# Optimization experiments

Measured on AMD Instinct MI355X. Metric: run time of the kernel, lower is better.

The kernel has to match this reference:

```python
import jax, jax.numpy as jnp
from jax import lax

D_MODEL = 1024
BATCH = 2
SEQ = 8192
DEPTH = 1

HEAD_DIM = 64
N_RWKV_HEADS = 8
RWKV_WIDTH = N_RWKV_HEADS * HEAD_DIM
DECAY_LORA = 64
AAA_LORA = 64
GATE_LORA = 128
GN_EPS = 64e-5
N_Q_HEADS = 8
N_KV_HEADS = 2
Q_PER_KV = N_Q_HEADS // N_KV_HEADS
ATTN_WIDTH = N_Q_HEADS * HEAD_DIM
KV_WIDTH = N_KV_HEADS * HEAD_DIM
WINDOW = 128
BLOCK = 128
RWKV_COLS = 3 * RWKV_WIDTH + DECAY_LORA + AAA_LORA + GATE_LORA
ATTN_COLS = ATTN_WIDTH + 2 * KV_WIDTH
IN_COLS = RWKV_COLS + ATTN_COLS
MIX_WIDTH = RWKV_WIDTH + ATTN_WIDTH
D_FF = 2816
NORM_EPS = 1e-5


def rms_norm(x, g):
    xf = x.astype(jnp.float32)
    y = xf * lax.rsqrt(jnp.mean(xf * xf, axis=-1, keepdims=True) + NORM_EPS)
    return (y * g.astype(jnp.float32)).astype(x.dtype)


def swiglu(x, w_gate, w_up, w_down):
    return (jax.nn.silu(x @ w_gate) * (x @ w_up)) @ w_down


def rwkv7_time_mix(p, shift_mix, w0, w2, a0, a2, g2, k_k, k_a, r_k, ln_w, ln_b):
    f32 = jnp.float32
    B, S, _ = p.shape
    H, N = N_RWKV_HEADS, HEAD_DIM
    p = p.astype(f32)
    p_prev = jnp.pad(p, ((0, 0), (1, 0), (0, 0)))[:, :-1]
    p = p + (p_prev - p) * shift_mix.astype(f32)
    cuts = [RWKV_WIDTH, 2 * RWKV_WIDTH, 3 * RWKV_WIDTH,
            3 * RWKV_WIDTH + DECAY_LORA, 3 * RWKV_WIDTH + DECAY_LORA + AAA_LORA]
    r, k, v, w_lo, a_lo, g_lo = jnp.split(p, cuts, axis=-1)
    w = -jax.nn.softplus(-(w0.astype(f32) + jnp.tanh(w_lo) @ w2.astype(f32))) - 0.5
    a = jax.nn.sigmoid(a0.astype(f32) + a_lo @ a2.astype(f32))
    g = jax.nn.sigmoid(g_lo) @ g2.astype(f32)
    kk = (k * k_k.astype(f32)).reshape(B, S, H, N)
    kk = kk / jnp.maximum(jnp.sqrt(jnp.sum(kk * kk, axis=-1, keepdims=True)), 1e-12)
    k = k * (1.0 + (a - 1.0) * k_a.astype(f32))
    rh, kh, vh, ah = [t.reshape(B, S, H, N) for t in (r, k, v, a)]
    decay = jnp.exp(-jnp.exp(w)).reshape(B, S, H, N)
    bh = kk * ah

    def step(state, inp):
        r_t, w_t, k_t, v_t, kk_t, b_t = inp
        sa = jnp.einsum('bhvk,bhk->bhv', state, -kk_t)
        state = (state * w_t[:, :, None, :] + sa[..., None] * b_t[:, :, None, :]
                 + v_t[..., None] * k_t[:, :, None, :])
        return state, jnp.einsum('bhvk,bhk->bhv', state, r_t)

    seq_first = lambda t: jnp.moveaxis(t, 1, 0)
    s0 = jnp.zeros((B, H, N, N), f32)
    _, o = lax.scan(step, s0, tuple(seq_first(t) for t in (rh, decay, kh, vh, kk, bh)))
    o = jnp.moveaxis(o, 0, 1)
    mu = jnp.mean(o, axis=-1, keepdims=True)
    var = jnp.mean(jnp.square(o - mu), axis=-1, keepdims=True)
    o = ((o - mu) * lax.rsqrt(var + GN_EPS)).reshape(B, S, RWKV_WIDTH)
    o = o * ln_w.astype(f32) + ln_b.astype(f32)
    bonus = jnp.sum(rh * kh * r_k.astype(f32), axis=-1, keepdims=True) * vh
    return (o + bonus.reshape(B, S, RWKV_WIDTH)) * g


def sliding_window_sink_attention(q, k, v, sinks):
    f32 = jnp.float32
    B, S, _ = q.shape
    nb = S // BLOCK
    qb = q.astype(f32).reshape(B, nb, BLOCK, N_KV_HEADS, Q_PER_KV, HEAD_DIM)
    kb = k.astype(f32).reshape(B, nb, BLOCK, N_KV_HEADS, HEAD_DIM)
    vb = v.astype(f32).reshape(B, nb, BLOCK, N_KV_HEADS, HEAD_DIM)

    def with_prev_block(t):
        prev = jnp.pad(t, ((0, 0), (1, 0), (0, 0), (0, 0), (0, 0)))[:, :-1]
        return jnp.concatenate([prev, t], axis=2)

    kb, vb = with_prev_block(kb), with_prev_block(vb)
    scores = jnp.einsum('bnqhgd,bnkhd->bnhgqk', qb, kb) * (HEAD_DIM ** -0.5)
    qi = jnp.arange(BLOCK)[:, None]
    kj = jnp.arange(2 * BLOCK)[None, :]
    dist = qi + BLOCK - kj
    band = (dist >= 0) & (dist < WINDOW)
    valid = band[None] & ((jnp.arange(nb)[:, None, None] > 0) | (kj[None] >= BLOCK))
    scores = jnp.where(valid[None, :, None, None], scores, -jnp.inf)
    sink = jnp.broadcast_to(sinks.astype(f32).reshape(N_KV_HEADS, Q_PER_KV, 1, 1),
                            scores.shape[:-1] + (1,))
    probs = jax.nn.softmax(jnp.concatenate([scores, sink], axis=-1), axis=-1)[..., :-1]
    out = jnp.einsum('bnhgqk,bnkhd->bnqhgd', probs, vb)
    return out.reshape(B, S, ATTN_WIDTH)


def setup_inputs(seed: int = 0) -> dict:
    key = jax.random.key(seed)
    ks = jax.random.split(key, 26)
    L, D, F, R = DEPTH, D_MODEL, D_FF, RWKV_WIDTH
    nrm = lambda i, shape, scale: scale * jax.random.normal(ks[i], shape, jnp.float32)
    chan = jnp.arange(R, dtype=jnp.float32) / (R - 1)
    w0_base = -5.5 + 5.0 * chan ** 0.85
    return {
        'x': nrm(0, (BATCH, SEQ, D), 1.0),
        'norm_ffn1': 1.0 + nrm(1, (L, D), 0.01),
        'ffn1_gate': nrm(2, (L, D, F), D ** -0.5),
        'ffn1_up': nrm(3, (L, D, F), D ** -0.5),
        'ffn1_down': nrm(4, (L, F, D), F ** -0.5),
        'norm_mix': 1.0 + nrm(5, (L, D), 0.01),
        'w_in': nrm(6, (L, D, IN_COLS), D ** -0.5),
        'b_in_attn': nrm(7, (L, ATTN_COLS), 0.01),
        'rwkv_shift_mix': jax.random.uniform(ks[8], (L, RWKV_COLS), jnp.float32),
        'rwkv_w0': w0_base[None, :] + nrm(9, (L, R), 0.1),
        'rwkv_w2': nrm(10, (L, DECAY_LORA, R), 0.1 * DECAY_LORA ** -0.5),
        'rwkv_a0': nrm(11, (L, R), 0.1),
        'rwkv_a2': nrm(12, (L, AAA_LORA, R), AAA_LORA ** -0.5),
        'rwkv_g2': nrm(13, (L, GATE_LORA, R), GATE_LORA ** -0.5),
        'rwkv_k_k': 0.85 + nrm(14, (L, R), 0.05),
        'rwkv_k_a': 1.0 + nrm(15, (L, R), 0.05),
        'rwkv_r_k': nrm(16, (L, N_RWKV_HEADS, HEAD_DIM), 0.1),
        'rwkv_ln_w': 1.0 + nrm(17, (L, R), 0.01),
        'rwkv_ln_b': nrm(18, (L, R), 0.01),
        'attn_sinks': nrm(19, (L, N_Q_HEADS), 1.0),
        'w_out': nrm(20, (L, MIX_WIDTH, D), 0.5 * MIX_WIDTH ** -0.5),
        'norm_ffn2': 1.0 + nrm(21, (L, D), 0.01),
        'ffn2_gate': nrm(22, (L, D, F), D ** -0.5),
        'ffn2_up': nrm(23, (L, D, F), D ** -0.5),
        'ffn2_down': nrm(24, (L, F, D), F ** -0.5),
        'norm_final': 1.0 + nrm(25, (D,), 0.01),
    }


def reference(x, norm_ffn1, ffn1_gate, ffn1_up, ffn1_down, norm_mix, w_in, b_in_attn,
              rwkv_shift_mix, rwkv_w0, rwkv_w2, rwkv_a0, rwkv_a2, rwkv_g2, rwkv_k_k, rwkv_k_a,
              rwkv_r_k, rwkv_ln_w, rwkv_ln_b, attn_sinks, w_out, norm_ffn2, ffn2_gate, ffn2_up,
              ffn2_down, norm_final):
    for l in range(DEPTH):
        h = rms_norm(x, norm_ffn1[l])
        x = x + 0.5 * swiglu(h, ffn1_gate[l], ffn1_up[l], ffn1_down[l])
        h = rms_norm(x, norm_mix[l])
        p = h @ w_in[l]
        p_rwkv = p[..., :RWKV_COLS]
        p_attn = p[..., RWKV_COLS:] + b_in_attn[l]
        q, k, v = jnp.split(p_attn, [ATTN_WIDTH, ATTN_WIDTH + KV_WIDTH], axis=-1)
        o_rwkv = rwkv7_time_mix(p_rwkv, rwkv_shift_mix[l], rwkv_w0[l], rwkv_w2[l], rwkv_a0[l],
                                rwkv_a2[l], rwkv_g2[l], rwkv_k_k[l], rwkv_k_a[l], rwkv_r_k[l],
                                rwkv_ln_w[l], rwkv_ln_b[l])
        o_attn = sliding_window_sink_attention(q, k, v, attn_sinks[l])
        mixed = jnp.concatenate([o_rwkv.astype(x.dtype), o_attn.astype(x.dtype)], axis=-1)
        x = x + mixed @ w_out[l]
        h = rms_norm(x, norm_ffn2[l])
        x = x + 0.5 * swiglu(h, ffn2_gate[l], ffn2_up[l], ffn2_down[l])
    return rms_norm(x, norm_final)
```

## Files before the change

kernel.hip:

```cpp
#include <hip/hip_runtime.h>
#include <hip/hip_cooperative_groups.h>
#include <cstdio>
#include <cstdint>
namespace cg = cooperative_groups;
namespace pg8 {
#define PG8_LAS __attribute__((address_space(3)))
typedef unsigned short bf16_t;
typedef short bf16x8 __attribute__((ext_vector_type(8)));
typedef float f32x4 __attribute__((ext_vector_type(4)));
typedef unsigned u32x4 __attribute__((ext_vector_type(4)));
constexpr int BM = 256, BK = 64, HALF = 128, HTB = HALF * BK * 2  , STAGE_BYTES = 8 * HTB, NXCD = 8, WGM = 8;

__host__ __device__ __forceinline__ int lds_byte(int r, int c) { const int st = (r >> 4) * 2 + (c >> 5), rr = r & 15, cc = c & 31, ob = rr * 64 + cc * 2; return st * 1024 + (ob ^ (((ob >> 9) & 1) << 5)); }
__host__ __device__ __forceinline__ void stage_rc(int b, int& R, int& C) { const int st = b / 1024, sb = b % 1024, swz = sb ^ (((sb >> 9) & 1) << 5); R = (st >> 1) * 16 + swz / 64; C = (st & 1) * 32 + (swz % 64) / 2; }
__host__ __device__ __forceinline__ int perm32(int rho) { const int n = rho >> 4, i = rho & 15; return 8 * (i >> 2) + 4 * n + (i & 3); }

struct Unit { int pm, pn; };
struct Gemm { const bf16_t* A; const bf16_t* Bt; int M, N, K; };

struct StaticOrder {
    int nM, nN, nwg, G, c;
    __host__ __device__ void init(int M, int N, int G_, int c_) { nM = M / BM; nN = N / BM; nwg = nM * nN; G = G_; c = c_; }
    __host__ __device__ bool next(int i, Unit& u) const {
        const long L = (long)i * G + c; if (L >= nwg) return false;
// ... 305 lines not shown
          if (n < 512) { if (k < 64) { v0 = w2[k * 512 + n]; v1 = w2[(k + 1) * 512 + n]; } }
          else if (n < 1024) { if (k >= 64 && k < 128) { v0 = a2[(k - 64) * 512 + n - 512]; v1 = a2[(k - 63) * 512 + n - 512]; } }
          else { if (k >= 128) { v0 = g2[(k - 128) * 512 + n - 1024]; v1 = g2[(k - 127) * 512 + n - 1024]; } }
          *(unsigned*)(WL + (size_t)n * 256 + k) = cvt_pk_bf16(v0, v1); } }
    { const float* x = inp(0); bf16* XB = (bf16*)(ws + WS_XB); float* ss0 = (float*)(ws + WS_SS);
      for (int m = gw; m < M; m += NGW) { const f32x4* xr = (const f32x4*)(x + (size_t)m * DM) + lane; float s = 0.f; f32x4 v[4];
#pragma unroll
          for (int j = 0; j < 4; ++j) { v[j] = xr[64 * j]; s += (v[j][0] * v[j][0] + v[j][1] * v[j][1]) + (v[j][2] * v[j][2] + v[j][3] * v[j][3]); }
          s = wave_sum(s);
          v2u* o8 = (v2u*)(XB + (size_t)m * DM) + lane;
#pragma unroll
          for (int j = 0; j < 4; ++j) { v2u w; w.x = cvt_pk_bf16(v[j][0], v[j][1]); w.y = cvt_pk_bf16(v[j][2], v[j][3]); o8[64 * j] = w; }
          if (lane < 16) ss0[(size_t)m * 16 + lane] = (lane == 0) ? s : 0.f; } }
}

__device__ __forceinline__ void r1_phase(const Params& p, int wave) {
    const bf16* P = (const bf16*)(p.ws + WS_BIG); bf16* LIN = (bf16*)(p.ws + WS_LIN); const float* mix = inp(8);
    for (int idx = blockIdx.x * NTHR + TIDX; idx < M * 32; idx += gridDim.x * NTHR) {
        const int row = idx >> 5, g8 = idx & 31, col = 1536 + 8 * g8; const bool hp = (row & (SEQ - 1)) != 0;
        const v4u c = *(const v4u*)(P + (size_t)row * NIN + col); v4u q = (v4u){0u, 0u, 0u, 0u}; if (hp) q = *(const v4u*)(P + (size_t)(row - 1) * NIN + col);
        const f32x4 m0 = *(const f32x4*)(mix + col), m1 = *(const f32x4*)(mix + col + 4);
        float x[8];
#pragma unroll
        for (int e = 0; e < 4; ++e) { const float c0 = bflo(c[e]), c1 = bfhi(c[e]), q0 = bflo(q[e]), q1 = bfhi(q[e]); const float ma = (e < 2) ? m0[2 * e] : m1[2 * e - 4], mb = (e < 2) ? m0[2 * e + 1] : m1[2 * e - 3];
            x[2 * e] = c0 + (q0 - c0) * ma; x[2 * e + 1] = c1 + (q1 - c1) * mb; }
        if (g8 < 8) {
#pragma unroll
            for (int e = 0; e < 8; ++e) x[e] = tanhf(x[e]);
        } else if (g8 >= 16) {
#pragma unroll
            for (int e = 0; e < 8; ++e) x[e] = 1.0f / (1.0f + expf(-x[e]));
        }
        v4u o; o.x = cvt_pk_bf16(x[0], x[1]); o.y = cvt_pk_bf16(x[2], x[3]); o.z = cvt_pk_bf16(x[4], x[5]); o.w = cvt_pk_bf16(x[6], x[7]);
        *(v4u*)(LIN + (size_t)row * 256 + 8 * g8) = o;
    }
}

constexpr int SC_W = 0, SC_B = 1, SC_K = 2, SC_KK = 3, SC_V = 4, SC_R = 5, SC_O = 6, SC_BC = 7;
template <bool P3> __device__ __forceinline__ void scan_load(const Params& p, float* sm, int b, int h, int t0, int wave) {
    const int tid = TIDX, tt = tid >> 3, c8 = (tid & 7) * 8, hc = h * 64 + c8;
    const bf16* P = (const bf16*)(p.ws + WS_BIG); const float* DEC = (const float*)(p.ws + WS_DEC); const bf16* AA = (const bf16*)(p.ws + WS_AA);
    const float* mix = inp(8); const float* k_k = inp(14); const float* k_a = inp(15); const float* r_k = inp(16);
    const int gr = b * SEQ + t0 + tt; const bool hp = (t0 + tt) > 0;
    const bf16* prow = P + (size_t)gr * NIN + hc;
    float r[8], k[8], v[8];
#define SHIFT_LOAD(dst, off) do { const v4u c_ = *(const v4u*)(prow + (off)); v4u q_ = (v4u){0u, 0u, 0u, 0u}; if (hp) q_ = *(const v4u*)(prow + (off) - NIN); \
        const f32x4 m0_ = *(const f32x4*)(mix + hc + (off)), m1_ = *(const f32x4*)(mix + hc + (off) + 4); \
        _Pragma("unroll") for (int e = 0; e < 4; ++e) { const float c0 = bflo(c_[e]), c1 = bfhi(c_[e]), q0 = bflo(q_[e]), q1 = bfhi(q_[e]); const float ma = (e < 2) ? m0_[2 * e] : m1_[2 * e - 4], mb = (e < 2) ? m0_[2 * e + 1] : m1_[2 * e - 3]; \
            dst[2 * e] = c0 + (q0 - c0) * ma; dst[2 * e + 1] = c1 + (q1 - c1) * mb; } } while (0)
    SHIFT_LOAD(k, 512); SHIFT_LOAD(v, 1024);
    if (P3) SHIFT_LOAD(r, 0);
#undef SHIFT_LOAD
    const f32x4 d0 = *(const f32x4*)(DEC + (size_t)gr * RW + hc), d1 = *(const f32x4*)(DEC + (size_t)gr * RW + hc + 4);
    const v4u av = *(const v4u*)(AA + (size_t)gr * RW + hc);
    const f32x4 kk0 = *(const f32x4*)(k_k + hc), kk1 = *(const f32x4*)(k_k + hc + 4), ka0 = *(const f32x4*)(k_a + hc), ka1 = *(const f32x4*)(k_a + hc + 4);
    float a[8], kk[8], kp[8], bb[8]; float ssq = 0.f;
#pragma unroll
    for (int e = 0; e < 4; ++e) { a[2 * e] = bflo(av[e]); a[2 * e + 1] = bfhi(av[e]); }
#pragma unroll
    for (int e = 0; e < 8; ++e) { const float kkw = (e < 4) ? kk0[e] : kk1[e - 4], kaw = (e < 4) ? ka0[e] : ka1[e - 4];
        kk[e] = k[e] * kkw; ssq += kk[e] * kk[e]; kp[e] = k[e] * (1.0f + (a[e] - 1.0f) * kaw); }
    ssq = sum8(ssq);
    const float inv = 1.0f / fmaxf(sqrtf(ssq), 1e-12f);
#pragma unroll
    for (int e = 0; e < 8; ++e) { kk[e] *= inv; bb[e] = kk[e] * a[e]; }
    float* base = sm + tt * 64 + c8;
    *(f32x4*)(base + SC_W * 4096) = d0; *(f32x4*)(base + SC_W * 4096 + 4) = d1;
    *(f32x4*)(base + SC_B * 4096) = (f32x4){bb[0], bb[1], bb[2], bb[3]}; *(f32x4*)(base + SC_B * 4096 + 4) = (f32x4){bb[4], bb[5], bb[6], bb[7]};
    *(f32x4*)(base + SC_K * 4096) = (f32x4){kp[0], kp[1], kp[2], kp[3]}; *(f32x4*)(base + SC_K * 4096 + 4) = (f32x4){kp[4], kp[5], kp[6], kp[7]};
    *(f32x4*)(base + SC_KK * 4096) = (f32x4){kk[0], kk[1], kk[2], kk[3]}; *(f32x4*)(base + SC_KK * 4096 + 4) = (f32x4){kk[4], kk[5], kk[6], kk[7]};
    *(f32x4*)(base + SC_V * 4096) = (f32x4){v[0], v[1], v[2], v[3]}; *(f32x4*)(base + SC_V * 4096 + 4) = (f32x4){v[4], v[5], v[6], v[7]};
    if (P3) {
        *(f32x4*)(base + SC_R * 4096) = (f32x4){r[0], r[1], r[2], r[3]}; *(f32x4*)(base + SC_R * 4096 + 4) = (f32x4){r[4], r[5], r[6], r[7]};
        const f32x4 rk0 = *(const f32x4*)(r_k + hc), rk1 = *(const f32x4*)(r_k + hc + 4); float bc = 0.f;
#pragma unroll
        for (int e = 0; e < 8; ++e) bc += r[e] * kp[e] * ((e < 4) ? rk0[e] : rk1[e - 4]);
        bc = sum8(bc);
        if ((tid & 7) == 0) sm[SC_BC * 4096 + tt] = bc;
    }
}
#define LO2(v) __builtin_shufflevector(v, v, 0, 1)
#define HI2(v) __builtin_shufflevector(v, v, 2, 3)
template <int RPL, bool WITH_O, bool REAL> __device__ __forceinline__ void scan_run(const float* sm, f32x2 (&S)[RPL][2], int cs, int rowbase) {
#pragma unroll 2
    for (int t = 0; t < 64; ++t) {
        const float* st = sm + t * 64 + 4 * cs;
        const f32x4 w4 = *(const f32x4*)(st + SC_W * 4096), b4 = *(const f32x4*)(st + SC_B * 4096), kk4 = *(const f32x4*)(st + SC_KK * 4096);
        const f32x2 w01 = LO2(w4), w23 = HI2(w4), b01 = LO2(b4), b23 = HI2(b4), kk01 = LO2(kk4), kk23 = HI2(kk4);
        f32x2 k01 = (f32x2){0.f, 0.f}, k23 = k01, r01 = k01, r23 = k01;
        if (REAL) { const f32x4 k4 = *(const f32x4*)(st + SC_K * 4096); k01 = LO2(k4); k23 = HI2(k4); }
        if (WITH_O) { const f32x4 r4 = *(const f32x4*)(st + SC_R * 4096); r01 = LO2(r4); r23 = HI2(r4); }
        float vv[RPL];
        if (REAL) {
            if (RPL == 4) { const f32x4 v4 = *(const f32x4*)(sm + SC_V * 4096 + t * 64 + rowbase); vv[0] = v4[0]; vv[1] = v4[1]; vv[RPL - 2] = v4[2]; vv[RPL - 1] = v4[3]; }
            else { const f32x2 v2 = *(const f32x2*)(sm + SC_V * 4096 + t * 64 + rowbase); vv[0] = v2[0]; vv[RPL - 1] = v2[1]; }
        }
        float oo[RPL];
#pragma unroll
        for (int j = 0; j < RPL; ++j) {
            f32x2 pp = S[j][0] * kk01; pp = S[j][1] * kk23 + pp;
            const float nsa = -sum16(pp[0] + pp[1]);
            const f32x2 nsa2 = (f32x2){nsa, nsa};
            f32x2 t01 = nsa2 * b01, t23 = nsa2 * b23;
            if (REAL) { const f32x2 v2 = (f32x2){vv[j], vv[j]}; t01 = v2 * k01 + t01; t23 = v2 * k23 + t23; }
            S[j][0] = S[j][0] * w01 + t01; S[j][1] = S[j][1] * w23 + t23;
            if (WITH_O) { f32x2 qq = S[j][0] * r01; qq = S[j][1] * r23 + qq; oo[j] = sum16(qq[0] + qq[1]); }
        }
        if (WITH_O) { if (cs == 0) {
#pragma unroll
            for (int j = 0; j < RPL; ++j) ((float*)sm)[SC_O * 4096 + t * 64 + rowbase + j] = oo[j]; } }
    }
}
__device__ __forceinline__ void scan_pass1(const Params& p, float* sm, int wave, int lane) {
    float* PST = (float*)(p.ws + WS_PST); float* LST = (float*)(p.ws + WS_LST);
    const int cs = lane & 15, rg = lane >> 4; const bool real = wave < 4; const int rowbase = (wave & 3) * 16 + rg * 4;
    constexpr int NU = BATCH * (NCH - 1) * 8;
    for (int u = blockIdx.x; u < NU; u += gridDim.x) {
        const int h = u & 7, bc = u >> 3, c = bc % (NCH - 1), b = bc / (NCH - 1);
        f32x2 S[4][2];
#pragma unroll
        for (int j = 0; j < 4; ++j)
#pragma unroll
            for (int e = 0; e < 4; ++e) S[j][e >> 1][e & 1] = (!real && (rowbase + j == 4 * cs + e)) ? 1.0f : 0.0f;
        for (int sub = 0; sub < 2; ++sub) {
            __syncthreads();
            scan_load<false>(p, sm, b, h, c * CH + sub * 64, wave);
            __syncthreads();
            if (real) scan_run<4, false, true>(sm, S, cs, rowbase); else scan_run<4, false, false>(sm, S, cs, rowbase);
        }
        float* dst = (real ? LST : PST) + ((size_t)((b * NCH + c) * 8 + h)) * 4096 + rowbase * 64 + 4 * cs;
#pragma unroll
        for (int j = 0; j < 4; ++j) *(f32x4*)(dst + j * 64) = (f32x4){S[j][0][0], S[j][0][1], S[j][1][0], S[j][1][1]};
    }
}
__device__ __forceinline__ void scan_pass2(const Params& p, float* sm, int wave) {
    const float* PST = (const float*)(p.ws + WS_PST); float* LST = (float*)(p.ws + WS_LST);
    const int lane = lane_id(), tid = (wave << 6) | lane, vb = (blockIdx.x & 7) * (gridDim.x >> 3) + (blockIdx.x >> 3);
    if (vb >= 128) return;
    const int chain = vb >> 3, row = (vb & 7) * 8 + wave, b = chain >> 3, h = chain & 7;
    float* Pb = sm; float* Sw = sm + 8192 + wave * 64;
    constexpr int NS = NCH - 1;
#define UOFF(c) ((size_t)((b * NCH + (c)) * 8 + h) * 4096)
#define LDP(X0, X1, LX, c) do { X0 = *(const f32x4*)(PST + UOFF(c) + tid * 8); X1 = *(const f32x4*)(PST + UOFF(c) + tid * 8 + 4); LX = LST[UOFF(c) + row * 64 + lane]; } while (0)
    f32x4 A0, A1, B0, B1, C0, C1; float LA = 0.f, LB = 0.f, LC = 0.f, Lcur;
    __syncthreads();
    LDP(A0, A1, LA, 0);
    *(f32x4*)(Pb + tid * 8) = A0; *(f32x4*)(Pb + tid * 8 + 4) = A1; Lcur = LA;
    Sw[lane] = 0.f;
    LDP(B0, B1, LB, 1); LDP(C0, C1, LC, 2); LDP(A0, A1, LA, 3);
    __syncthreads();
#define P2STEP(c, X0, X1, LX) do { float Lnx = 0.f; \
        if ((c) + 1 < NS) { float* Pn = Pb + (((c) + 1) & 1) * 4096; *(f32x4*)(Pn + tid * 8) = X0; *(f32x4*)(Pn + tid * 8 + 4) = X1; Lnx = LX; } \
        if ((c) + 4 < NS) LDP(X0, X1, LX, (c) + 4); \
        const float* Pc = Pb + ((c) & 1) * 4096 + lane; float a0 = 0.f, a1 = 0.f, a2 = 0.f, a3 = 0.f; \
        _Pragma("unroll") for (int i = 0; i < 64; i += 4) { const f32x4 s4 = *(const f32x4*)(Sw + i); \
            a0 += s4[0] * Pc[(i + 0) * 64]; a1 += s4[1] * Pc[(i + 1) * 64]; a2 += s4[2] * Pc[(i + 2) * 64]; a3 += s4[3] * Pc[(i + 3) * 64]; } \
        const float sn = ((a0 + a1) + (a2 + a3)) + Lcur; LST[UOFF(c) + row * 64 + lane] = sn; Sw[lane] = sn; Lcur = Lnx; \
        __syncthreads(); } while (0)
    for (int c = 0; c < NS; c += 3) { P2STEP(c, B0, B1, LB); P2STEP(c + 1, C0, C1, LC); P2STEP(c + 2, A0, A1, LA); }
    static_assert(NS % 3 == 0, "pass 2 is unrolled by 3");
#undef P2STEP
#undef LDP
#undef UOFF
}
__device__ __forceinline__ void scan_pass3(const Params& p, float* sm, int wave, int lane) {
    const float* LST = (const float*)(p.ws + WS_LST); const bf16* GG = (const bf16*)(p.ws + WS_GG); bf16* MIX = (bf16*)(p.ws + WS_MIX);
    const float* ln_w = inp(17); const float* ln_b = inp(18);
    const int tid = TIDX, cs = lane & 15, rg = lane >> 4, rowbase = wave * 8 + rg * 2;
    constexpr int NU = BATCH * NCH * 8;
    for (int u = blockIdx.x; u < NU; u += gridDim.x) {
        const int h = u & 7, bc = u >> 3, c = bc % NCH, b = bc / NCH;
        f32x2 S[2][2];
        if (c > 0) { const float* src = LST + ((size_t)((b * NCH + c - 1) * 8 + h)) * 4096 + rowbase * 64 + 4 * cs;
#pragma unroll
            for (int j = 0; j < 2; ++j) { const f32x4 s4 = *(const f32x4*)(src + j * 64); S[j][0] = LO2(s4); S[j][1] = HI2(s4); } }
        else {
#pragma unroll
            for (int j = 0; j < 2; ++j) { S[j][0] = (f32x2){0.f, 0.f}; S[j][1] = (f32x2){0.f, 0.f}; } }
        for (int sub = 0; sub < 2; ++sub) {
            __syncthreads();
            scan_load<true>(p, sm, b, h, c * CH + sub * 64, wave);
            __syncthreads();
            scan_run<2, true, true>(sm, S, cs, rowbase);
            __syncthreads();
            const int tt = tid >> 3, c8 = (tid & 7) * 8, hc = h * 64 + c8; const int gr = b * SEQ + c * CH + sub * 64 + tt;
            const f32x4 o0 = *(const f32x4*)(sm + SC_O * 4096 + tt * 64 + c8), o1 = *(const f32x4*)(sm + SC_O * 4096 + tt * 64 + c8 + 4);
            const f32x4 v0 = *(const f32x4*)(sm + SC_V * 4096 + tt * 64 + c8), v1 = *(const f32x4*)(sm + SC_V * 4096 + tt * 64 + c8 + 4);
            const float bcv = sm[SC_BC * 4096 + tt];
            float mu = ((o0[0] + o0[1]) + (o0[2] + o0[3])) + ((o1[0] + o1[1]) + (o1[2] + o1[3])); mu = sum8(mu) * (1.0f / 64.0f);
            const f32x4 e0 = o0 - mu, e1 = o1 - mu;
            float var = ((e0[0] * e0[0] + e0[1] * e0[1]) + (e0[2] * e0[2] + e0[3] * e0[3])) + ((e1[0] * e1[0] + e1[1] * e1[1]) + (e1[2] * e1[2] + e1[3] * e1[3])); var = sum8(var) * (1.0f / 64.0f);
            const float rs = 1.0f / sqrtf(var + 64e-5f);
            const f32x4 lw0 = *(const f32x4*)(ln_w + hc), lw1 = *(const f32x4*)(ln_w + hc + 4), lb0 = *(const f32x4*)(ln_b + hc), lb1 = *(const f32x4*)(ln_b + hc + 4);
            const v4u gv = *(const v4u*)(GG + (size_t)gr * RW + hc);
            f32x4 y0 = (e0 * rs) * lw0 + lb0 + v0 * bcv, y1 = (e1 * rs) * lw1 + lb1 + v1 * bcv;
            y0[0] *= bflo(gv[0]); y0[1] *= bfhi(gv[0]); y0[2] *= bflo(gv[1]); y0[3] *= bfhi(gv[1]); y1[0] *= bflo(gv[2]); y1[1] *= bfhi(gv[2]); y1[2] *= bflo(gv[3]); y1[3] *= bfhi(gv[3]);
            v4u w; w.x = cvt_pk_bf16(y0[0], y0[1]); w.y = cvt_pk_bf16(y0[2], y0[3]); w.z = cvt_pk_bf16(y1[0], y1[1]); w.w = cvt_pk_bf16(y1[2], y1[3]);
            *(v4u*)(MIX + (size_t)gr * DM + hc) = w;
        }
    }
}

constexpr int AT_KS = 0, AT_VT = 256 * 72 * 2, AT_PS = AT_VT + 64 * 280 * 2, AT_PSW = 16 * 168 * 2;
__device__ __forceinline__ void attn_phase(const Params& p, unsigned char* lds, int wave, int lane) {
    const bf16* P = (const bf16*)(p.ws + WS_BIG); bf16* MIX = (bf16*)(p.ws + WS_MIX); const float* sinks = inp(19);
    const int tid = TIDX; bf16* Ks = (bf16*)(lds + AT_KS); bf16* Vt = (bf16*)(lds + AT_VT); bf16* Ps = (bf16*)(lds + AT_PS + wave * AT_PSW);
    const int fr = lane & 15, fq = lane >> 4;
    for (int u = blockIdx.x; u < BATCH * 64 * 2; u += gridDim.x) {
        const int g = u & 1, qb = (u >> 1) & 63, b = u >> 7, q0 = qb * 128;
        __syncthreads();
        { const int key = tid >> 1, half = tid & 1; const bool valid = (qb > 0) || (key >= 128);
          const bf16* src = P + (size_t)(b * SEQ + q0 - 128 + key) * NIN + 1792 + 512 + g * 64 + half * 32;
#pragma unroll
          for (int i = 0; i < 4; ++i) { v4u kx = (v4u){0u, 0u, 0u, 0u}, vx = kx; if (valid) { kx = *(const v4u*)(src + 8 * i); vx = *(const v4u*)(src + 128 + 8 * i); }
              *(v4u*)(Ks + key * 72 + half * 32 + 8 * i) = kx;
#pragma unroll
              for (int e = 0; e < 4; ++e) { const int d = half * 32 + 8 * i + 2 * e; Vt[d * 280 + key] = (bf16)(vx[e] & 0xffffu); Vt[(d + 1) * 280 + key] = (bf16)(vx[e] >> 16); } }
// ... 77 lines not shown
    XcdBarrier b; b.bar = bar; b.x = xb_xcc_id(); b.st = st; b.wave = wave;
    if (wave == 0 && lane_id() == 0) (void)xb_add(&bar[XB_XCNT(b.x)], 1u);
    return b;
}
__device__ __forceinline__ void xcd_barrier_complete(unsigned* bar, unsigned x, unsigned& nloc, unsigned& nx) {
    const unsigned G = gridDim.x * gridDim.y * gridDim.z;
    unsigned sum, cnt, mine, sp = 0u;
    for (;;) {
        sum = 0u; cnt = 0u; mine = 0u;
#pragma unroll
        for (unsigned j = 0; j < 16; ++j) { const unsigned c = xb_ld(&bar[XB_XCNT(j)]); sum += c; cnt += (c > 0u) ? 1u : 0u; mine = (j == x) ? c : mine; }
        if (sum == G) break;
        __builtin_amdgcn_s_sleep(1);
        if ((++sp & 255u) == 0u) { if (xb_ld(&bar[XB_TMO])) break; if (sp > XB_SPIN_CAP) { atomicAdd(&bar[XB_TMO], 1u); break; } }
    }
    nloc = mine > 0u ? mine : 1u; nx = cnt > 0u ? cnt : 1u;
}

__device__ __forceinline__ void xcd_barrier(const XcdBarrier& b) {
    asm volatile("s_waitcnt vmcnt(0)" ::: "memory");
    __syncthreads();
    if (b.wave == 0 && lane_id() == 0) {
        unsigned* bar = b.bar;
        __builtin_amdgcn_s_waitcnt(0);
        unsigned nloc = b.st[0], nx = b.st[1];
        if (nloc == 0u) { xcd_barrier_complete(bar, b.x, nloc, nx); b.st[0] = nloc; b.st[1] = nx; }
        const unsigned old = xb_add(&bar[XB_XSUB(b.x)], 1u);
        const unsigned gen = old / nloc;
        if (old + 1u == (gen + 1u) * nloc) {
            __builtin_amdgcn_fence(__ATOMIC_RELEASE, "agent");
            asm volatile("s_waitcnt vmcnt(0)" ::: "memory");
            const unsigned og = xb_add(&bar[XB_TOP], 1u);
            const unsigned tg = og / nx;
            if (og + 1u == (tg + 1u) * nx) xb_add(&bar[XB_TOPGEN], 1u);
            else XB_SPIN(xb_ld(&bar[XB_TOPGEN]) == tg, bar);
            __builtin_amdgcn_fence(__ATOMIC_ACQUIRE, "agent");
            xb_add(&bar[XB_XGEN(b.x)], 1u);
            asm volatile("s_waitcnt vmcnt(0)" ::: "memory");
        } else {
            XB_SPIN(xb_ld(&bar[XB_XGEN(b.x)]) == gen, bar);
            __builtin_amdgcn_fence(__ATOMIC_ACQUIRE, "agent");
            asm volatile("s_waitcnt vmcnt(0)" ::: "memory");
        }
    }
    __syncthreads();
}

constexpr int LDS_BYTES = 147456;
constexpr int NPHASE = 12;
#ifndef DUPMASK
#define DUPMASK 0
#endif
__global__ void __launch_bounds__(NTHR, 2) hymba_fwd(Params p) {
    extern __shared__ __attribute__((aligned(16))) unsigned char lds[];
    cg::grid_group grid = cg::this_grid();
    const int wave = __builtin_amdgcn_readfirstlane((int)threadIdx.x >> 6); const int lane = lane_id(); const int tid = (wave << 6) | lane;
    unsigned char* ws = p.ws;
    PG8_LAS unsigned char* lds3 = (PG8_LAS unsigned char*)lds;
    float* ss = (float*)(ws + WS_SS);
    bf16* XB = (bf16*)(ws + WS_XB); bf16* ACT = (bf16*)(ws + WS_BIG); bf16* PB = (bf16*)(ws + WS_BIG);
    const int lo = p.ph_lo, hi = p.ph_hi;
#define IN(k) (lo <= (k) && (k) < hi)
#define REP(k) for (int rep_ = 0; rep_ < 1 + ((DUPMASK >> (k)) & 1); ++rep_)
#ifndef DUPBAR
#define DUPBAR 0
#endif
#define SEAM(k) do { if (IN(k) && IN((k) + 1)) { for (int rb_ = 0; rb_ <= DUPBAR; ++rb_) xcd_barrier(xbar); } } while (0)
    unsigned* bctr = (unsigned*)(ws + WS_CTL);
    volatile LAS unsigned* misc = (volatile LAS unsigned*)(lds3 + 131072 + 1024);
    if (wave == 0 && lane < 2) misc[lane] = 0u;
    if (blockIdx.x == 0) for (int i = tid; i < XCD_BAR_WORDS; i += NTHR) __hip_atomic_store(bctr + i, 0u, __ATOMIC_RELAXED, __HIP_MEMORY_SCOPE_AGENT);
    if (IN(0)) REP(0) { p0_prologue(p, lds, wave, lane_id()); }
    grid.sync();
    XcdBarrier xbar = xcd_barrier_post(bctr, misc, wave);
    if (IN(1)) REP(1) { pg8::Gemm g{XB, (const bf16*)(ws + WS_WGU1), M, 2 * FF, DM}; pg8::StaticOrder S; S.init(M, 2 * FF, gridDim.x, blockIdx.x);
        pg8::EpiSwiGLU E{ACT, ss, FF}; pg8::gemm_phase<pg8::EpiSwiGLU, pg8::StaticOrder, true, true>(lds3, g, S, E, wave); } SEAM(1);
    if (IN(2)) REP(2) { pg8::Gemm g{ACT, (const bf16*)(ws + WS_WD1), M, DM, FF}; pg8::StaticOrder S; S.init(M, DM, gridDim.x, blockIdx.x);
        pg8::EpiRes E{inp(0), p.out, XB, ss + (size_t)M * 16, 0.5f}; pg8::gemm_phase<pg8::EpiRes, pg8::StaticOrder, true, true>(lds3, g, S, E, wave); } SEAM(2);
    if (IN(3)) REP(3) { pg8::Gemm g{XB, (const bf16*)(ws + WS_WIN), M, NIN, DM}; pg8::StaticOrder S; S.init(M, NIN, gridDim.x, blockIdx.x);
        pg8::EpiWin E{PB, ss + (size_t)M * 16, inp(7), 1792, NIN}; pg8::gemm_phase<pg8::EpiWin, pg8::StaticOrder, true, true>(lds3, g, S, E, wave); } SEAM(3);
    if (IN(4)) REP(4) { r1_phase(p, wave); } SEAM(4);
    if (IN(5)) REP(5) { pg8::Gemm g{(const bf16*)(ws + WS_LIN), (const bf16*)(ws + WS_WL), M, 1536, 256}; pg8::StaticOrder S; S.init(M, 1536, gridDim.x, blockIdx.x);
        pg8::EpiLora E{(float*)(ws + WS_DEC), (bf16*)(ws + WS_AA), (bf16*)(ws + WS_GG), inp(9), inp(11)}; pg8::gemm_phase<pg8::EpiLora, pg8::StaticOrder, true, true>(lds3, g, S, E, wave); } SEAM(5);
    if (IN(6)) REP(6) { scan_pass1(p, (float*)lds, wave, lane_id()); attn_phase(p, lds, wave, lane_id()); } SEAM(6);
    if (IN(7)) REP(7) { scan_pass2(p, (float*)lds, wave); } SEAM(7);
    if (IN(8)) REP(8) { scan_pass3(p, (float*)lds, wave, lane_id()); __syncthreads(); } SEAM(8);
    if (IN(9)) REP(9) { pg8::Gemm g{(const bf16*)(ws + WS_MIX), (const bf16*)(ws + WS_WOUT), M, DM, DM}; pg8::StaticOrder S; S.init(M, DM, gridDim.x, blockIdx.x);
        pg8::EpiRes E{p.out, p.out, XB, ss + (size_t)2 * M * 16, 1.0f}; pg8::gemm_phase<pg8::EpiRes, pg8::StaticOrder, true, true>(lds3, g, S, E, wave); } SEAM(9);
    if (IN(10)) REP(10) { pg8::Gemm g{XB, (const bf16*)(ws + WS_WGU2), M, 2 * FF, DM}; pg8::StaticOrder S; S.init(M, 2 * FF, gridDim.x, blockIdx.x);
        pg8::EpiSwiGLU E{ACT, ss + (size_t)2 * M * 16, FF}; pg8::gemm_phase<pg8::EpiSwiGLU, pg8::StaticOrder, true, true>(lds3, g, S, E, wave); } SEAM(10);
    if (IN(11)) REP(11) { pg8::Gemm g{ACT, (const bf16*)(ws + WS_WD2), M, DM, FF}; pg8::StaticOrder S; S.init(M, DM, gridDim.x, blockIdx.x);
        pg8::EpiRes E{p.out, p.out, nullptr, ss + (size_t)3 * M * 16, 0.5f}; pg8::gemm_phase<pg8::EpiRes, pg8::StaticOrder, true, true>(lds3, g, S, E, wave); } SEAM(11);
    if (IN(12)) REP(12) { final_norm(p, wave, lane_id()); }
#undef IN
#undef SEAM
}

extern "C" void kernel_launch(void* const* d_in, const int* in_sizes, int n_in, void* d_out, int out_size, void* d_ws, size_t ws_size, hipStream_t stream) {
    static int grid = 0;
    if (grid == 0) {
        if (n_in != 26 || out_size != M * DM || ws_size < WS_END) { fprintf(stderr, "kernel_launch: unexpected sizes n_in %d out %d ws %zu\n", n_in, out_size, ws_size); grid = -1; return; }
        int dev = 0, cus = 0, per_cu = 0;
        hipGetDevice(&dev); hipDeviceGetAttribute(&cus, hipDeviceAttributeMultiprocessorCount, dev);
        hipFuncSetAttribute((const void*)hymba_fwd, hipFuncAttributeMaxDynamicSharedMemorySize, LDS_BYTES);
        hipOccupancyMaxActiveBlocksPerMultiprocessor(&per_cu, (const void*)hymba_fwd, NTHR, LDS_BYTES);
        (void)hipGetLastError();
        if (per_cu < 1) per_cu = 1;
        grid = cus * per_cu; if (grid > 256) grid = 256;
        if (grid != 256) fprintf(stderr, "kernel_launch: grid %d (cus %d per_cu %d), kernel assumes 256\n", grid, cus, per_cu);
    }
    if (grid < 0) return;
    Params p{};
    for (int i = 0; i < 26; ++i) p.in[i] = (const float*)d_in[i];
    p.out = (float*)d_out; p.ws = (unsigned char*)d_ws; p.ph_lo = 0; p.ph_hi = NPHASE + 1;
    void* args[] = {&p};
    hipError_t e = hipLaunchCooperativeKernel((const void*)hymba_fwd, dim3(grid), dim3(NTHR), args, LDS_BYTES, stream);
    if (e != hipSuccess) fprintf(stderr, "cooperative launch failed: %s (grid %d)\n", hipGetErrorString(e), grid);
}
```

Measured before the change: 1.348 ms.

## Rework RWKV chunk scan lane layout with MFMA row reductions and multi-unit blocks

Replaces the pass-1 and pass-3 RWKV chunk scans with new variants. In these, each lane holds 16 state columns instead of 4, and the per-row dot-product reductions use an f32 MFMA instead of cross-lane shuffles. Each block now processes two (pass 1) or four (pass 3) head-chunk units concurrently using smaller time tiles in LDS. The old scan_run also gains software prefetching of the next timestep's operands. The aim is to cut shuffle-reduction latency and raise parallelism in the serial scan, at the cost of more registers per lane and more LDS slots per block.

```diff
diff --git a/kernel.hip b/kernel.hip
--- a/kernel.hip
+++ b/kernel.hip
@@ -411,19 +411,21 @@
 #define LO2(v) __builtin_shufflevector(v, v, 0, 1)
 #define HI2(v) __builtin_shufflevector(v, v, 2, 3)
 template <int RPL, bool WITH_O, bool REAL> __device__ __forceinline__ void scan_run(const float* sm, f32x2 (&S)[RPL][2], int cs, int rowbase) {
+    typedef float vrow_t __attribute__((ext_vector_type(RPL)));
+    const float* st0 = sm + 4 * cs;
+    f32x4 w4 = *(const f32x4*)(st0 + SC_W * 4096), b4 = *(const f32x4*)(st0 + SC_B * 4096), kk4 = *(const f32x4*)(st0 + SC_KK * 4096), k4 = w4, r4 = w4;
+    if (REAL) k4 = *(const f32x4*)(st0 + SC_K * 4096);
+    if (WITH_O) r4 = *(const f32x4*)(st0 + SC_R * 4096);
+    vrow_t v4; if (REAL) v4 = *(const vrow_t*)(sm + SC_V * 4096 + rowbase);
 #pragma unroll 2
     for (int t = 0; t < 64; ++t) {
-        const float* st = sm + t * 64 + 4 * cs;
-        const f32x4 w4 = *(const f32x4*)(st + SC_W * 4096), b4 = *(const f32x4*)(st + SC_B * 4096), kk4 = *(const f32x4*)(st + SC_KK * 4096);
-        const f32x2 w01 = LO2(w4), w23 = HI2(w4), b01 = LO2(b4), b23 = HI2(b4), kk01 = LO2(kk4), kk23 = HI2(kk4);
-        f32x2 k01 = (f32x2){0.f, 0.f}, k23 = k01, r01 = k01, r23 = k01;
-        if (REAL) { const f32x4 k4 = *(const f32x4*)(st + SC_K * 4096); k01 = LO2(k4); k23 = HI2(k4); }
-        if (WITH_O) { const f32x4 r4 = *(const f32x4*)(st + SC_R * 4096); r01 = LO2(r4); r23 = HI2(r4); }
-        float vv[RPL];
-        if (REAL) {
-            if (RPL == 4) { const f32x4 v4 = *(const f32x4*)(sm + SC_V * 4096 + t * 64 + rowbase); vv[0] = v4[0]; vv[1] = v4[1]; vv[RPL - 2] = v4[2]; vv[RPL - 1] = v4[3]; }
-            else { const f32x2 v2 = *(const f32x2*)(sm + SC_V * 4096 + t * 64 + rowbase); vv[0] = v2[0]; vv[RPL - 1] = v2[1]; }
-        }
+        const int tn = (t + 1) & 63;
+        const float* st = st0 + tn * 64;
+        const f32x4 nw4 = *(const f32x4*)(st + SC_W * 4096), nb4 = *(const f32x4*)(st + SC_B * 4096), nkk4 = *(const f32x4*)(st + SC_KK * 4096);
+        f32x4 nk4 = nw4, nr4 = nw4; vrow_t nv4;
+        if (REAL) { nk4 = *(const f32x4*)(st + SC_K * 4096); nv4 = *(const vrow_t*)(sm + SC_V * 4096 + tn * 64 + rowbase); }
+        if (WITH_O) nr4 = *(const f32x4*)(st + SC_R * 4096);
+        const f32x2 w01 = LO2(w4), w23 = HI2(w4), b01 = LO2(b4), b23 = HI2(b4), kk01 = LO2(kk4), kk23 = HI2(kk4), k01 = LO2(k4), k23 = HI2(k4), r01 = LO2(r4), r23 = HI2(r4);
         float oo[RPL];
 #pragma unroll
         for (int j = 0; j < RPL; ++j) {
@@ -431,13 +433,14 @@
             const float nsa = -sum16(pp[0] + pp[1]);
             const f32x2 nsa2 = (f32x2){nsa, nsa};
             f32x2 t01 = nsa2 * b01, t23 = nsa2 * b23;
-            if (REAL) { const f32x2 v2 = (f32x2){vv[j], vv[j]}; t01 = v2 * k01 + t01; t23 = v2 * k23 + t23; }
+            if (REAL) { const f32x2 v2 = (f32x2){v4[j], v4[j]}; t01 = v2 * k01 + t01; t23 = v2 * k23 + t23; }
             S[j][0] = S[j][0] * w01 + t01; S[j][1] = S[j][1] * w23 + t23;
             if (WITH_O) { f32x2 qq = S[j][0] * r01; qq = S[j][1] * r23 + qq; oo[j] = sum16(qq[0] + qq[1]); }
         }
         if (WITH_O) { if (cs == 0) {
 #pragma unroll
             for (int j = 0; j < RPL; ++j) ((float*)sm)[SC_O * 4096 + t * 64 + rowbase + j] = oo[j]; } }
+        w4 = nw4; b4 = nb4; kk4 = nkk4; k4 = nk4; r4 = nr4; if (REAL) v4 = nv4;
     }
 }
 __device__ __forceinline__ void scan_pass1(const Params& p, float* sm, int wave, int lane) {
@@ -462,6 +465,152 @@
         for (int j = 0; j < 4; ++j) *(f32x4*)(dst + j * 64) = (f32x4){S[j][0][0], S[j][0][1], S[j][1][0], S[j][1][1]};
     }
 }
+__device__ __forceinline__ float rowsum4(float part) {
+    const f32x4 z = (f32x4){0.f, 0.f, 0.f, 0.f};
+    const f32x4 d = __builtin_amdgcn_mfma_f32_16x16x4f32(1.0f, part, z, 0, 0, 0);
+    return d[0];
+}
+template <bool P3, int TS> __device__ __forceinline__ void scanL_load(const Params& p, float* su, float* bcl, int b, int h, int t0, int tt, int c8, bool bcw) {
+    const int hc = h * 64 + c8;
+    const bf16* P = (const bf16*)(p.ws + WS_BIG); const float* DEC = (const float*)(p.ws + WS_DEC); const bf16* AA = (const bf16*)(p.ws + WS_AA);
+    const float* mix = inp(8); const float* k_k = inp(14); const float* k_a = inp(15); const float* r_k = inp(16);
+    const int gr = b * SEQ + t0 + tt; const bool hp = (t0 + tt) > 0;
+    const bf16* prow = P + (size_t)gr * NIN + hc;
+    float r[8], k[8], v[8];
+#define SHIFT_LOAD(dst, off) do { const v4u c_ = *(const v4u*)(prow + (off)); v4u q_ = (v4u){0u, 0u, 0u, 0u}; if (hp) q_ = *(const v4u*)(prow + (off) - NIN); \
+        const f32x4 m0_ = *(const f32x4*)(mix + hc + (off)), m1_ = *(const f32x4*)(mix + hc + (off) + 4); \
+        _Pragma("unroll") for (int e = 0; e < 4; ++e) { const float c0 = bflo(c_[e]), c1 = bfhi(c_[e]), q0 = bflo(q_[e]), q1 = bfhi(q_[e]); const float ma = (e < 2) ? m0_[2 * e] : m1_[2 * e - 4], mb = (e < 2) ? m0_[2 * e + 1] : m1_[2 * e - 3]; \
+            dst[2 * e] = c0 + (q0 - c0) * ma; dst[2 * e + 1] = c1 + (q1 - c1) * mb; } } while (0)
+    SHIFT_LOAD(k, 512); SHIFT_LOAD(v, 1024);
+    if (P3) SHIFT_LOAD(r, 0);
+#undef SHIFT_LOAD
+    const f32x4 d0 = *(const f32x4*)(DEC + (size_t)gr * RW + hc), d1 = *(const f32x4*)(DEC + (size_t)gr * RW + hc + 4);
+    const v4u av = *(const v4u*)(AA + (size_t)gr * RW + hc);
+    const f32x4 kk0 = *(const f32x4*)(k_k + hc), kk1 = *(const f32x4*)(k_k + hc + 4), ka0 = *(const f32x4*)(k_a + hc), ka1 = *(const f32x4*)(k_a + hc + 4);
+    float a[8], kk[8], kp[8], bb[8]; float ssq = 0.f;
+#pragma unroll
+    for (int e = 0; e < 4; ++e) { a[2 * e] = bflo(av[e]); a[2 * e + 1] = bfhi(av[e]); }
+#pragma unroll
+    for (int e = 0; e < 8; ++e) { const float kkw = (e < 4) ? kk0[e] : kk1[e - 4], kaw = (e < 4) ? ka0[e] : ka1[e - 4];
+        kk[e] = k[e] * kkw; ssq += kk[e] * kk[e]; kp[e] = k[e] * (1.0f + (a[e] - 1.0f) * kaw); }
+    ssq = sum8(ssq);
+    const float inv = 1.0f / fmaxf(sqrtf(ssq), 1e-12f);
+#pragma unroll
+    for (int e = 0; e < 8; ++e) { kk[e] *= inv; bb[e] = kk[e] * a[e]; }
+    constexpr int AS = TS * 64;
+    float* base = su + tt * 64 + c8;
+    *(f32x4*)(base + SC_W * AS) = d0; *(f32x4*)(base + SC_W * AS + 4) = d1;
+    *(f32x4*)(base + SC_B * AS) = (f32x4){bb[0], bb[1], bb[2], bb[3]}; *(f32x4*)(base + SC_B * AS + 4) = (f32x4){bb[4], bb[5], bb[6], bb[7]};
+    *(f32x4*)(base + SC_K * AS) = (f32x4){kp[0], kp[1], kp[2], kp[3]}; *(f32x4*)(base + SC_K * AS + 4) = (f32x4){kp[4], kp[5], kp[6], kp[7]};
+    *(f32x4*)(base + SC_KK * AS) = (f32x4){kk[0], kk[1], kk[2], kk[3]}; *(f32x4*)(base + SC_KK * AS + 4) = (f32x4){kk[4], kk[5], kk[6], kk[7]};
+    *(f32x4*)(base + SC_V * AS) = (f32x4){v[0], v[1], v[2], v[3]}; *(f32x4*)(base + SC_V * AS + 4) = (f32x4){v[4], v[5], v[6], v[7]};
+    if (P3) {
+        *(f32x4*)(base + SC_R * AS) = (f32x4){r[0], r[1], r[2], r[3]}; *(f32x4*)(base + SC_R * AS + 4) = (f32x4){r[4], r[5], r[6], r[7]};
+        const f32x4 rk0 = *(const f32x4*)(r_k + hc), rk1 = *(const f32x4*)(r_k + hc + 4); float bc = 0.f;
+#pragma unroll
+        for (int e = 0; e < 8; ++e) bc += r[e] * kp[e] * ((e < 4) ? rk0[e] : rk1[e - 4]);
+        bc = sum8(bc);
+        if (bcw) bcl[tt] = bc;
+    }
+}
+#define LD16(dst, ptr) do { const f32x4 x0_ = *(const f32x4*)(ptr), x1_ = *(const f32x4*)((ptr) + 4), x2_ = *(const f32x4*)((ptr) + 8), x3_ = *(const f32x4*)((ptr) + 12); \
+        dst[0] = LO2(x0_); dst[1] = HI2(x0_); dst[2] = LO2(x1_); dst[3] = HI2(x1_); dst[4] = LO2(x2_); dst[5] = HI2(x2_); dst[6] = LO2(x3_); dst[7] = HI2(x3_); } while (0)
+template <int RPL, bool WITH_O, bool REAL, int TS> __device__ __forceinline__ void scanL_run(float* su, f32x2 (&S)[RPL][8], int r, int g, int rowbase) {
+    constexpr int AS = TS * 64;
+#pragma unroll 1
+    for (int t = 0; t < TS; ++t) {
+        const float* st = su + t * 64 + 16 * g;
+        f32x2 w2[8], b2[8], kk2[8], k2[8], r2[8];
+        LD16(kk2, st + SC_KK * AS); LD16(w2, st + SC_W * AS); LD16(b2, st + SC_B * AS);
+        if (REAL) LD16(k2, st + SC_K * AS);
+        if (WITH_O) LD16(r2, st + SC_R * AS);
+        float vv[RPL];
+#pragma unroll
+        for (int j = 0; j < RPL; ++j) vv[j] = REAL ? su[SC_V * AS + t * 64 + rowbase + 16 * j + r] : 0.f;
+#pragma unroll
+        for (int j = 0; j < RPL; ++j) {
+            f32x2 p0 = S[j][0] * kk2[0], p1 = S[j][1] * kk2[1];
+#pragma unroll
+            for (int i = 2; i < 8; i += 2) { p0 = S[j][i] * kk2[i] + p0; p1 = S[j][i + 1] * kk2[i + 1] + p1; }
+            p0 += p1;
+            const float nsa = -rowsum4(p0[0] + p0[1]);
+            const f32x2 nsa2 = (f32x2){nsa, nsa}, v2 = (f32x2){vv[j], vv[j]};
+            f32x2 q0 = (f32x2){0.f, 0.f}, q1 = q0;
+#pragma unroll
+            for (int i = 0; i < 8; ++i) { f32x2 tt_ = nsa2 * b2[i]; if (REAL) tt_ = v2 * k2[i] + tt_; S[j][i] = S[j][i] * w2[i] + tt_;
+                if (WITH_O) { if (i & 1) q1 = S[j][i] * r2[i] + q1; else q0 = S[j][i] * r2[i] + q0; } }
+            if (WITH_O) { q0 += q1; const float o = rowsum4(q0[0] + q0[1]); if (g == 0) su[SC_O * AS + t * 64 + rowbase + 16 * j + r] = o; }
+        }
+    }
+}
+__device__ __forceinline__ void scanL_pass1(const Params& p, float* sm, int wave) {
+    constexpr int TS = 32, SLOT = 5 * TS * 64, NPAIR = BATCH * (NCH - 1) * 8 / 2;
+    float* PST = (float*)(p.ws + WS_PST); float* LST = (float*)(p.ws + WS_LST);
+    const int lane = lane_id(), tid = (wave << 6) | lane, r = lane & 15, g = lane >> 4, u2 = wave >> 2, wq = wave & 3; const bool real = wq < 2; const int rowbase = (wq & 1) * 32;
+    float* su = sm + u2 * SLOT;
+    const int ltt = (tid >> 3) & 31, lc8 = (tid & 7) * 8;
+    for (int up = blockIdx.x; up < NPAIR; up += gridDim.x) {
+        const int u = 2 * up + u2, h = u & 7, bc = u >> 3, c = bc % (NCH - 1), b = bc / (NCH - 1);
+        f32x2 S[2][8];
+#pragma unroll
+        for (int j = 0; j < 2; ++j)
+#pragma unroll
+            for (int i = 0; i < 8; ++i) { const int row = rowbase + 16 * j + r, col = 16 * g + 2 * i; S[j][i] = (f32x2){(!real && row == col) ? 1.f : 0.f, (!real && row == col + 1) ? 1.f : 0.f}; }
+        for (int sub = 0; sub < CH / TS; ++sub) {
+            __syncthreads();
+            scanL_load<false, TS>(p, su, nullptr, b, h, c * CH + sub * TS, ltt, lc8, false);
+            __syncthreads();
+            if (real) scanL_run<2, false, true, TS>(su, S, r, g, rowbase); else scanL_run<2, false, false, TS>(su, S, r, g, rowbase);
+        }
+        float* dst = (real ? LST : PST) + ((size_t)((b * NCH + c) * 8 + h)) * 4096 + 16 * g;
+#pragma unroll
+        for (int j = 0; j < 2; ++j) { float* d = dst + (rowbase + 16 * j + r) * 64;
+#pragma unroll
+            for (int i = 0; i < 4; ++i) *(f32x4*)(d + 4 * i) = (f32x4){S[j][2 * i][0], S[j][2 * i][1], S[j][2 * i + 1][0], S[j][2 * i + 1][1]}; }
+    }
+}
+__device__ __forceinline__ void scanL_pass3(const Params& p, float* sm, int wave) {
+    constexpr int TS = 16, AS = TS * 64, SLOT = 7 * AS, NQ = BATCH * NCH * 8 / 4;
+    const float* LST = (const float*)(p.ws + WS_LST); const bf16* GG = (const bf16*)(p.ws + WS_GG); bf16* MIX = (bf16*)(p.ws + WS_MIX);
+    const float* ln_w = inp(17); const float* ln_b = inp(18);
+    const int lane = lane_id(), tid = (wave << 6) | lane, r = lane & 15, g = lane >> 4, u4 = wave >> 1, rowbase = (wave & 1) * 32;
+    float* su = sm + u4 * SLOT; float* bcl = sm + 4 * SLOT + u4 * TS;
+    const int tt = (tid >> 3) & 15, c8 = (tid & 7) * 8;
+    for (int uq = blockIdx.x; uq < NQ; uq += gridDim.x) {
+        const int u = 4 * uq + u4, h = u & 7, bc = u >> 3, c = bc % NCH, b = bc / NCH, hc = h * 64 + c8;
+        f32x2 S[2][8];
+#pragma unroll
+        for (int j = 0; j < 2; ++j) {
+            if (c > 0) { const float* src = LST + ((size_t)((b * NCH + c - 1) * 8 + h)) * 4096 + (rowbase + 16 * j + r) * 64 + 16 * g;
+#pragma unroll
+                for (int i = 0; i < 4; ++i) { const f32x4 s4 = *(const f32x4*)(src + 4 * i); S[j][2 * i] = LO2(s4); S[j][2 * i + 1] = HI2(s4); } }
+            else {
+#pragma unroll
+                for (int i = 0; i < 8; ++i) S[j][i] = (f32x2){0.f, 0.f}; } }
+        for (int sub = 0; sub < CH / TS; ++sub) {
+            __syncthreads();
+            scanL_load<true, TS>(p, su, bcl, b, h, c * CH + sub * TS, tt, c8, (tid & 7) == 0);
+            __syncthreads();
+            scanL_run<2, true, true, TS>(su, S, r, g, rowbase);
+            __syncthreads();
+            const int gr = b * SEQ + c * CH + sub * TS + tt;
+            const f32x4 o0 = *(const f32x4*)(su + SC_O * AS + tt * 64 + c8), o1 = *(const f32x4*)(su + SC_O * AS + tt * 64 + c8 + 4);
+            const f32x4 v0 = *(const f32x4*)(su + SC_V * AS + tt * 64 + c8), v1 = *(const f32x4*)(su + SC_V * AS + tt * 64 + c8 + 4);
+            const float bcv = bcl[tt];
+            float mu = ((o0[0] + o0[1]) + (o0[2] + o0[3])) + ((o1[0] + o1[1]) + (o1[2] + o1[3])); mu = sum8(mu) * (1.0f / 64.0f);
+            const f32x4 e0 = o0 - mu, e1 = o1 - mu;
+            float var = ((e0[0] * e0[0] + e0[1] * e0[1]) + (e0[2] * e0[2] + e0[3] * e0[3])) + ((e1[0] * e1[0] + e1[1] * e1[1]) + (e1[2] * e1[2] + e1[3] * e1[3])); var = sum8(var) * (1.0f / 64.0f);
+            const float rs = 1.0f / sqrtf(var + 64e-5f);
+            const f32x4 lw0 = *(const f32x4*)(ln_w + hc), lw1 = *(const f32x4*)(ln_w + hc + 4), lb0 = *(const f32x4*)(ln_b + hc), lb1 = *(const f32x4*)(ln_b + hc + 4);
+            const v4u gv = *(const v4u*)(GG + (size_t)gr * RW + hc);
+            f32x4 y0 = (e0 * rs) * lw0 + lb0 + v0 * bcv, y1 = (e1 * rs) * lw1 + lb1 + v1 * bcv;
+            y0[0] *= bflo(gv[0]); y0[1] *= bfhi(gv[0]); y0[2] *= bflo(gv[1]); y0[3] *= bfhi(gv[1]); y1[0] *= bflo(gv[2]); y1[1] *= bfhi(gv[2]); y1[2] *= bflo(gv[3]); y1[3] *= bfhi(gv[3]);
+            v4u w; w.x = cvt_pk_bf16(y0[0], y0[1]); w.y = cvt_pk_bf16(y0[2], y0[3]); w.z = cvt_pk_bf16(y1[0], y1[1]); w.w = cvt_pk_bf16(y1[2], y1[3]);
+            *(v4u*)(MIX + (size_t)gr * DM + hc) = w;
+        }
+    }
+}
+
 __device__ __forceinline__ void scan_pass2(const Params& p, float* sm, int wave) {
     const float* PST = (const float*)(p.ws + WS_PST); float* LST = (float*)(p.ws + WS_LST);
     const int lane = lane_id(), tid = (wave << 6) | lane, vb = (blockIdx.x & 7) * (gridDim.x >> 3) + (blockIdx.x >> 3);
@@ -705,9 +854,9 @@
     if (IN(4)) REP(4) { r1_phase(p, wave); } SEAM(4);
     if (IN(5)) REP(5) { pg8::Gemm g{(const bf16*)(ws + WS_LIN), (const bf16*)(ws + WS_WL), M, 1536, 256}; pg8::StaticOrder S; S.init(M, 1536, gridDim.x, blockIdx.x);
         pg8::EpiLora E{(float*)(ws + WS_DEC), (bf16*)(ws + WS_AA), (bf16*)(ws + WS_GG), inp(9), inp(11)}; pg8::gemm_phase<pg8::EpiLora, pg8::StaticOrder, true, true>(lds3, g, S, E, wave); } SEAM(5);
-    if (IN(6)) REP(6) { scan_pass1(p, (float*)lds, wave, lane_id()); attn_phase(p, lds, wave, lane_id()); } SEAM(6);
+    if (IN(6)) REP(6) { scanL_pass1(p, (float*)lds, wave); attn_phase(p, lds, wave, lane_id()); } SEAM(6);
     if (IN(7)) REP(7) { scan_pass2(p, (float*)lds, wave); } SEAM(7);
-    if (IN(8)) REP(8) { scan_pass3(p, (float*)lds, wave, lane_id()); __syncthreads(); } SEAM(8);
+    if (IN(8)) REP(8) { scanL_pass3(p, (float*)lds, wave); __syncthreads(); } SEAM(8);
     if (IN(9)) REP(9) { pg8::Gemm g{(const bf16*)(ws + WS_MIX), (const bf16*)(ws + WS_WOUT), M, DM, DM}; pg8::StaticOrder S; S.init(M, DM, gridDim.x, blockIdx.x);
         pg8::EpiRes E{p.out, p.out, XB, ss + (size_t)2 * M * 16, 1.0f}; pg8::gemm_phase<pg8::EpiRes, pg8::StaticOrder, true, true>(lds3, g, S, E, wave); } SEAM(9);
     if (IN(10)) REP(10) { pg8::Gemm g{XB, (const bf16*)(ws + WS_WGU2), M, 2 * FF, DM}; pg8::StaticOrder S; S.init(M, 2 * FF, gridDim.x, blockIdx.x);
```

After: 1.316 ms. -2.4%, faster.
